# Performance work log

Hardware: AMD Instinct MI355X
Metric: run time of the kernel (lower is better)

Reference implementation:

```python
import math
import jax, jax.numpy as jnp
from jax import lax
import numpy as np

D_MODEL = 1024
BATCH = 4
SEQ = 4096
DEPTH = 2

GRID_W = 64
CTX_LEN = 256

ATTN_HEADS = 8
ATTN_KV_HEADS = 2
HEAD_DIM = 64
ATTN_REP = ATTN_HEADS // ATTN_KV_HEADS
ATTN_WIDTH = ATTN_HEADS * HEAD_DIM
KV_WIDTH = ATTN_KV_HEADS * HEAD_DIM
AXIS_ROT = HEAD_DIM // 2
ROPE_THETA = 10000.0
Q_BLOCK = 128

SSD_HEADS = 8
SSD_HEAD_DIM = 64
SSD_INNER = SSD_HEADS * SSD_HEAD_DIM
SSD_STATE = 64
SSD_GROUPS = 2
SSD_HPG = SSD_HEADS // SSD_GROUPS
SSD_GN = SSD_GROUPS * SSD_STATE
SSD_CONV = 3
SSD_CONV_DIM = SSD_INNER + 2 * SSD_GN
SSD_CHUNK = 128

SC_WIDTH = 512
SC_CONV = 3

N_BRANCH = 3

N_EXPERTS = 16
EXPERT_FF = 2048
CAPACITY_FACTOR = 2

ALPHA = (2 * DEPTH) ** 0.25
BETA = (8 * DEPTH) ** -0.25

N_MOD = 6
EPS = 1e-6

CTX_COLS = (KV_WIDTH, KV_WIDTH, SSD_CONV_DIM, 2 * SSD_HEADS)
LAT_COLS = (ATTN_WIDTH, SSD_INNER, SC_WIDTH, SC_WIDTH, SC_WIDTH, N_BRANCH * D_MODEL)
CTX_STATE_COLS = sum(CTX_COLS)
IN_COLS = CTX_STATE_COLS + sum(LAT_COLS)


def split_cols(p, sizes):
    return jnp.split(p, np.cumsum(sizes)[:-1].tolist(), axis=-1)


def layer_norm(x, g=None, b=None):
    xf = x.astype(jnp.float32)
    mu = jnp.mean(xf, axis=-1, keepdims=True)
    var = jnp.mean(jnp.square(xf - mu), axis=-1, keepdims=True)
    y = (xf - mu) * lax.rsqrt(var + EPS)
    if g is not None:
        y = y * g.astype(jnp.float32) + b.astype(jnp.float32)
    return y.astype(x.dtype)


def rms_norm(x, g):
    xf = x.astype(jnp.float32)
    y = xf * lax.rsqrt(jnp.mean(jnp.square(xf), axis=-1, keepdims=True) + EPS)
    return (y * g.astype(jnp.float32)).astype(x.dtype)


def modulate(x, shift, scale):
    return layer_norm(x) * (1.0 + scale) + shift


def dwconv_centred(u, w):
    k = w.shape[0]
    return lax.conv_general_dilated(
        u, w[:, None, :].astype(u.dtype), window_strides=(1,),
        padding=[(k // 2, k // 2)], dimension_numbers=('NWC', 'WIO', 'NWC'),
        feature_group_count=u.shape[-1])


def axial_rope(n):
    rows = n // GRID_W
    row = jnp.repeat(jnp.arange(rows), GRID_W).astype(jnp.float32)
    col = jnp.tile(jnp.arange(GRID_W), rows).astype(jnp.float32)
    inv = ROPE_THETA ** (-jnp.arange(0, AXIS_ROT, 2, dtype=jnp.float32) / AXIS_ROT)
    ang = jnp.stack([row[:, None] * inv, col[:, None] * inv], axis=1)
    return jnp.cos(ang), jnp.sin(ang)


def apply_rope(x, cos, sin):
    b, n, h, d = x.shape
    xa = x.reshape(b, n, h, 2, 2, AXIS_ROT // 2).astype(jnp.float32)
    x1, x2 = xa[..., 0, :], xa[..., 1, :]
    c, s = cos[None, :, None], sin[None, :, None]
    out = jnp.stack([x1 * c - x2 * s, x2 * c + x1 * s], axis=-2)
    return out.reshape(b, n, h, d).astype(x.dtype)


def attend(q, k, v):
    b, tq = q.shape[:2]
    qg = q.reshape(b, tq, ATTN_KV_HEADS, ATTN_REP, HEAD_DIM)
    s = jnp.einsum('bqgrd,bkgd->bgrqk', qg, k, preferred_element_type=jnp.float32) * (HEAD_DIM ** -0.5)
    p = jax.nn.softmax(s, axis=-1).astype(v.dtype)
    o = jnp.einsum('bgrqk,bkgd->bqgrd', p, v)
    return o.reshape(b, tq, ATTN_WIDTH)


def blocked_attention(q, k, v):
    b, n = q.shape[:2]
    nb = n // Q_BLOCK
    qb = q.reshape(b, nb, Q_BLOCK, ATTN_HEADS, HEAD_DIM).swapaxes(0, 1)
    ob = lax.map(lambda blk: attend(blk, k, v), qb)
    return ob.swapaxes(0, 1).reshape(b, n, ATTN_WIDTH)


def ssd_scan(xs, dt, a, bm, cm, h0):
    b, t, nh, hp = xs.shape
    L = SSD_CHUNK
    nc = t // L
    to_chunks = lambda u: u.reshape((b, nc, L) + u.shape[2:]).astype(jnp.float32)
    xc, dtc, bc, cc = to_chunks(xs), to_chunks(dt), to_chunks(bm), to_chunks(cm)
    acs = jnp.cumsum(dtc * a, axis=2)
    mask = jnp.tril(jnp.ones((L, L), dtype=bool))
    seg = acs[:, :, :, None, :] - acs[:, :, None, :, :]
    decay = jnp.exp(jnp.where(mask[:, :, None], seg, -jnp.inf))
    scores = jnp.einsum('bclhn,bcshn->bclsh', cc, bc) * decay
    y_diag = jnp.einsum('bclsh,bcsh,bcshp->bclhp', scores, dtc, xc)
    w_state = jnp.exp(acs[:, :, -1:, :] - acs) * dtc
    states = jnp.einsum('bclhn,bclh,bclhp->bchpn', bc, w_state, xc)
    chunk_decay = jnp.exp(acs[:, :, -1, :])

    def step(h, inp):
        st, dec = inp
        return dec[:, :, None, None] * h + st, h

    h_last, h_start = lax.scan(step, h0.astype(jnp.float32),
                               (jnp.moveaxis(states, 1, 0), jnp.moveaxis(chunk_decay, 1, 0)))
    h_start = jnp.moveaxis(h_start, 0, 1)
    y_off = jnp.einsum('bclhn,bchpn,bclh->bclhp', cc, h_start, jnp.exp(acs))
    return (y_diag + y_off).reshape(b, t, nh, hp), h_last


def ssd_bidirectional(xbc_raw, dt_raw, conv_w, conv_b, a_log, dt_bias, d_skip, h0_f, h0_b):
    b, t, _ = xbc_raw.shape
    xbc = jax.nn.silu(dwconv_centred(xbc_raw, conv_w) + conv_b)
    xs, bm, cm = split_cols(xbc, (SSD_INNER, SSD_GN, SSD_GN))
    xs = xs.reshape(b, t, SSD_HEADS, SSD_HEAD_DIM)
    bm = jnp.repeat(bm.reshape(b, t, SSD_GROUPS, SSD_STATE), SSD_HPG, axis=2)
    cm = jnp.repeat(cm.reshape(b, t, SSD_GROUPS, SSD_STATE), SSD_HPG, axis=2)
    dt = jax.nn.softplus(dt_raw.reshape(b, t, 2, SSD_HEADS).astype(jnp.float32)
                         + dt_bias.astype(jnp.float32))
    a = -jnp.exp(a_log.astype(jnp.float32))
    y_f, s_f = ssd_scan(xs, dt[:, :, 0], a[0], bm, cm, h0_f)
    flip = lambda u: jnp.flip(u, axis=1)
    y_b, s_b = ssd_scan(flip(xs), flip(dt[:, :, 1]), a[1], flip(bm), flip(cm), h0_b)
    y = y_f + flip(y_b) + d_skip.astype(jnp.float32)[:, None] * xs.astype(jnp.float32)
    return y.reshape(b, t, SSD_INNER).astype(xbc_raw.dtype), s_f, s_b


def merge_branches(ya, ys, yc, gate_cols, w_br_attn, w_br_ssd, w_br_conv, w_o):
    b, t = ya.shape[:2]
    g = jax.nn.sigmoid(gate_cols).reshape(b, t, N_BRANCH, D_MODEL)
    m = (g[:, :, 0] * (ya @ w_br_attn) + g[:, :, 1] * (ys @ w_br_ssd)
         + g[:, :, 2] * (yc @ w_br_conv))
    return m @ w_o


def token_mixer(h_ctx, h_lat, cos, sin, w_in, q_norm, k_norm, ssd_conv_w, ssd_conv_b,
                ssd_a_log, ssd_dt_bias, ssd_d, ssd_norm, sc_conv_w,
                w_br_attn, w_br_ssd, w_br_conv, w_o, need_ctx):
    b, n = h_lat.shape[:2]
    nctx = h_ctx.shape[1]
    if need_ctx:
        pc = split_cols(h_ctx @ w_in, CTX_COLS + LAT_COLS)
    else:
        pc = split_cols(h_ctx @ w_in[:, :CTX_STATE_COLS], CTX_COLS)
    k_c = rms_norm(pc[0].reshape(b, nctx, ATTN_KV_HEADS, HEAD_DIM), k_norm)
    v_c = pc[1].reshape(b, nctx, ATTN_KV_HEADS, HEAD_DIM)
    zeros_state = jnp.zeros((b, SSD_HEADS, SSD_HEAD_DIM, SSD_STATE), jnp.float32)
    ys_c, s_f, s_b = ssd_bidirectional(pc[2], pc[3], ssd_conv_w, ssd_conv_b, ssd_a_log,
                                       ssd_dt_bias, ssd_d, zeros_state, zeros_state)

    k_l, v_l, xbc_l, dt_l, q_l, z_l, scb_l, scc_l, scx_l, gate_l = split_cols(h_lat @ w_in, CTX_COLS + LAT_COLS)
    q_l = apply_rope(rms_norm(q_l.reshape(b, n, ATTN_HEADS, HEAD_DIM), q_norm), cos, sin)
    k_l = apply_rope(rms_norm(k_l.reshape(b, n, ATTN_KV_HEADS, HEAD_DIM), k_norm), cos, sin)
    keys = jnp.concatenate([k_c, k_l], axis=1)
    vals = jnp.concatenate([v_c, v_l.reshape(b, n, ATTN_KV_HEADS, HEAD_DIM)], axis=1)
    ya_l = blocked_attention(q_l, keys, vals)
    ys_l, _, _ = ssd_bidirectional(xbc_l, dt_l, ssd_conv_w, ssd_conv_b, ssd_a_log,
                                   ssd_dt_bias, ssd_d, s_f, s_b)
    ys_l = rms_norm(ys_l * jax.nn.silu(z_l), ssd_norm)
    yc_l = scb_l * dwconv_centred(scc_l * scx_l, sc_conv_w)
    out_l = merge_branches(ya_l, ys_l, yc_l, gate_l, w_br_attn, w_br_ssd, w_br_conv, w_o)

    out_c = None
    if need_ctx:
        q_c, z_c, scb_c, scc_c, scx_c, gate_c = pc[4:]
        q_c = rms_norm(q_c.reshape(b, nctx, ATTN_HEADS, HEAD_DIM), q_norm)
        ya_c = attend(q_c, k_c, v_c)
        ys_cg = rms_norm(ys_c * jax.nn.silu(z_c), ssd_norm)
        yc_c = scb_c * dwconv_centred(scc_c * scx_c, sc_conv_w)
        out_c = merge_branches(ya_c, ys_cg, yc_c, gate_c, w_br_attn, w_br_ssd, w_br_conv, w_o)
    return out_l, out_c


def ec_moe(h, w_router, w_gate, w_up, w_down):
    b, t, _ = h.shape
    cap = CAPACITY_FACTOR * t // N_EXPERTS
    aff = jax.nn.softmax((h @ w_router).astype(jnp.float32), axis=-1)
    top_aff, idx = lax.top_k(aff.swapaxes(1, 2), cap)
    bidx = jnp.arange(b)[:, None, None]
    xs = h[bidx, idx]
    hid = jax.nn.silu(jnp.einsum('becd,edf->becf', xs, w_gate)) * jnp.einsum('becd,edf->becf', xs, w_up)
    out = jnp.einsum('becf,efd->becd', hid, w_down) * top_aff[..., None].astype(h.dtype)
    return jnp.zeros_like(h).at[bidx, idx].add(out)


def setup_inputs(seed: int = 0) -> dict:
    key = jax.random.key(seed)
    ks = jax.random.split(key, 28)
    f32 = jnp.float32
    nrm = lambda k, shape, scale: scale * jax.random.normal(k, shape, f32)
    L, D = DEPTH, D_MODEL
    dt0 = jnp.exp(jax.random.uniform(ks[12], (L, 2, SSD_HEADS), f32,
                                     minval=math.log(1e-3), maxval=math.log(1e-1)))
    return {
        "x": nrm(ks[0], (BATCH, SEQ, D), 1.0),
        "c": nrm(ks[1], (BATCH, D), 1.0),
        "ctx": nrm(ks[2], (BATCH, CTX_LEN, D), 1.0),
        "c_ctx": nrm(ks[3], (D,), 1.0),
        "w_mod": nrm(ks[4], (L, D, N_MOD * D), 0.5 * D ** -0.5),
        "b_mod": nrm(ks[5], (L, N_MOD * D), 0.01),
        "w_in": nrm(ks[6], (L, D, IN_COLS), D ** -0.5),
        "q_norm": 1.0 + nrm(ks[7], (L, HEAD_DIM), 0.05),
        "k_norm": 1.0 + nrm(ks[8], (L, HEAD_DIM), 0.05),
        "ssd_conv_w": nrm(ks[9], (L, SSD_CONV, SSD_CONV_DIM), SSD_CONV ** -0.5),
        "ssd_conv_b": nrm(ks[10], (L, SSD_CONV_DIM), 0.01),
        "ssd_a_log": jnp.log(jax.random.uniform(ks[11], (L, 2, SSD_HEADS), f32, minval=1.0, maxval=16.0)),
        "ssd_dt_bias": dt0 + jnp.log(-jnp.expm1(-dt0)),
        "ssd_d": 1.0 + nrm(ks[13], (L, SSD_HEADS), 0.1),
        "ssd_norm": 1.0 + nrm(ks[14], (L, SSD_INNER), 0.05),
        "sc_conv_w": nrm(ks[15], (L, SC_CONV, SC_WIDTH), SC_CONV ** -0.5),
        "w_br_attn": nrm(ks[16], (L, ATTN_WIDTH, D), ATTN_WIDTH ** -0.5),
# ... rest of the reference not shown
```

## Files before the change

### kernel.hip

```cpp
#include <hip/hip_runtime.h>
#include <hip/hip_bf16.h>
#include <hip/hip_cooperative_groups.h>
#include <cstdio>
#include <cstdint>
namespace cg = cooperative_groups;

#define DI __device__ __forceinline__
#define LAS __attribute__((address_space(3)))
typedef unsigned short bf16_t;
typedef short bf16x8 __attribute__((ext_vector_type(8)));
typedef float f32x4 __attribute__((ext_vector_type(4)));
typedef float f32x2 __attribute__((ext_vector_type(2)));
typedef float f32x16 __attribute__((ext_vector_type(16)));
typedef unsigned u32x4 __attribute__((ext_vector_type(4)));
typedef unsigned u32x2 __attribute__((ext_vector_type(2)));

constexpr int DMODEL = 1024, NBATCH = 4, SEQL = 4096, CTXL = 256, TPB = SEQL + CTXL  , MR = NBATCH * TPB  ;
constexpr int NLAYER = 2, IN_COLS = 6672, NP = 6656;
constexpr int PK = 0, PV = 128, PXBC = 256, PQ = 1024, PZ = 1536, PSCB = 2048, PSCC = 2560, PSCX = 3072, PG = 3584;
constexpr int NEXP = 16, FF = 2048, ESTR = 2304  , NCH = 34  ;
constexpr float EPSF = 1e-6f;
constexpr float ALPHA_F = 1.4142135623730951f;
constexpr float QSCALE = 0.125f * 1.4426950408889634f;

constexpr size_t al256(size_t x) { return (x + 255) & ~(size_t)255; }
constexpr size_t WS_WIN = 0;
constexpr size_t WS_WBR = WS_WIN + al256((size_t)NLAYER * NP * 1024 * 2);
constexpr size_t WS_WO = WS_WBR + al256((size_t)NLAYER * 3 * 1024 * 512 * 2);
constexpr size_t WS_WGU = WS_WO + al256((size_t)NLAYER * 1024 * 1024 * 2);
constexpr size_t WS_WD = WS_WGU + al256((size_t)NLAYER * NEXP * 4096 * 1024 * 2);
constexpr size_t WS_XA = WS_WD + al256((size_t)NLAYER * NEXP * 1024 * 2048 * 2);
constexpr size_t WS_X1 = WS_XA + al256((size_t)MR * 1024 * 4);
constexpr size_t WS_H = WS_X1 + al256((size_t)MR * 1024 * 4);
constexpr size_t WS_PROJ = WS_H + al256((size_t)MR * 1024 * 2);
constexpr size_t WS_XS = WS_PROJ;
constexpr size_t WS_HID = WS_PROJ + al256((size_t)NEXP * ESTR * 1024 * 2);
constexpr size_t WS_Q = WS_PROJ + al256((size_t)MR * NP * 2);
constexpr size_t WS_K = WS_Q + al256((size_t)MR * 512 * 2);
constexpr size_t WS_V = WS_K + al256((size_t)MR * 128 * 2);
constexpr size_t WS_XBC = WS_V + al256((size_t)MR * 128 * 2);
constexpr size_t WS_YC = WS_XBC + al256((size_t)MR * 768 * 2);
constexpr size_t WS_YA = WS_YC + al256((size_t)MR * 512 * 2);
constexpr size_t WS_YS = WS_YA + al256((size_t)MR * 512 * 2);
constexpr size_t WS_YRAW = WS_YS + al256((size_t)MR * 512 * 2);
constexpr size_t WS_M = WS_YRAW + al256((size_t)MR * 512 * 2);
constexpr size_t WS_ST = WS_M + al256((size_t)MR * 1024 * 2);
constexpr size_t WS_DT = WS_ST + al256((size_t)2 * NBATCH * NCH * 8 * 4096 * 4);
constexpr size_t WS_ACS = WS_DT + al256((size_t)MR * 16 * 4);
constexpr size_t WS_AFF = WS_ACS + al256((size_t)MR * 16 * 4);
constexpr size_t WS_SLOT = WS_AFF + al256((size_t)MR * 16 * 4);
constexpr size_t WS_AFFSEL = WS_SLOT + al256((size_t)MR * 16 * 4);
constexpr size_t WS_MODV = WS_AFFSEL + al256((size_t)NEXP * ESTR * 4);
constexpr size_t WS_ROPE = WS_MODV + al256((size_t)NLAYER * 5 * 6144 * 4);
constexpr size_t WS_END = WS_ROPE + al256((size_t)64 * 16 * 2 * 4);
static_assert(WS_HID + (size_t)NEXP * ESTR * 2048 * 2 <= WS_Q, "MoE overlays fit inside PROJ");
static_assert(WS_END <= (size_t)1073741824, "workspace fits 1 GiB");

constexpr int LDS_BYTES = 147456;
constexpr int RING_BYTES = 131072;

struct Params {
    const float *x, *c, *ctx, *c_ctx, *w_mod, *b_mod, *w_in, *q_norm, *k_norm, *ssd_conv_w, *ssd_conv_b, *ssd_a_log, *ssd_dt_bias, *ssd_d, *ssd_norm, *sc_conv_w,
        *w_br_attn, *w_br_ssd, *w_br_conv, *w_o, *ln1_g, *ln1_b, *w_router, *w_exp_gate, *w_exp_up, *w_exp_down, *ln2_g, *ln2_b;
    float* out; unsigned char* ws; int ph_lo, ph_hi;
};

DI float wave_sum(float v) {
#pragma unroll
    for (int o = 1; o < 64; o <<= 1) v += __shfl_xor(v, o);
    return v;
}
DI int wave_sum_i(int v) {
#pragma unroll
    for (int o = 1; o < 64; o <<= 1) v += __shfl_xor(v, o);
    return v;
}
typedef __bf16 bf16x2_t __attribute__((ext_vector_type(2)));
DI unsigned pk2(float lo, float hi) { f32x2 v = {lo, hi}; bf16x2_t b = __builtin_convertvector(v, bf16x2_t); return __builtin_bit_cast(unsigned, b); }
DI float bflo(unsigned w) { return __uint_as_float(w << 16); }
DI float bfhi(unsigned w) { return __uint_as_float(w & 0xffff0000u); }
DI void unpack8(const u32x4 v, float (&f)[8]) { f[0] = bflo(v.x); f[1] = bfhi(v.x); f[2] = bflo(v.y); f[3] = bfhi(v.y); f[4] = bflo(v.z); f[5] = bfhi(v.z); f[6] = bflo(v.w); f[7] = bfhi(v.w); }
DI u32x4 pack8(const float (&f)[8]) { u32x4 o; o.x = pk2(f[0], f[1]); o.y = pk2(f[2], f[3]); o.z = pk2(f[4], f[5]); o.w = pk2(f[6], f[7]); return o; }
DI float sigmoidf_(float x) { return 1.f / (1.f + __expf(-x)); }
DI float siluf_(float x) { return x / (1.f + __expf(-x)); }
DI int crow(int r, int hi) { return (r & 3) + 8 * (r >> 2) + 4 * hi; }
DI void row_bp(int r, int& b, int& p) { b = r / TPB; p = r - b * TPB; }
DI const float* xsrc_row(const Params& P, int layer, int r) {
// ... 452 lines not shown
  #undef KRD
  #undef STEP
  #undef ENDW
  {auto rr=__builtin_amdgcn_permlane32_swap(__float_as_uint(l_reg),__float_as_uint(l_reg),false,false);l_reg=__uint_as_float(rr[0])+__uint_as_float(rr[1]);}
  if(hi==0)wsf[32+r32]=l_reg;asm volatile("s_waitcnt lgkmcnt(0)":::"memory");
  float rli[16];
  #pragma unroll
  for(int r=0;r<16;++r)rli[r]=__builtin_amdgcn_rcpf(wsf[32+crow(r,hi)]);
  bf16*Ow=O+(qrow0+wid*QBLK)*QP+h*D;
  { bf16*stg=(bf16*)(shm+LDS_OST)+wid*2048;
    #pragma unroll
    for(int r=0;r<16;++r){const int orow=crow(r,hi);
      #pragma unroll
      for(int d0=0;d0<2;++d0)stg[orow*64+d0*32+r32]=__float2bfloat16(o[d0][r]*rli[r]);}
    asm volatile("s_waitcnt lgkmcnt(0)":::"memory");
    #pragma unroll
    for(int i=0;i<4;++i){const int row=i*8+(lane>>3),ch=lane&7; const u32x4 v=*(const u32x4*)(stg+row*64+ch*8); ATTN_STORE16(Ow+(long)row*QP+ch*8,v);} }
  asm volatile("s_waitcnt lgkmcnt(0)\n\ts_barrier":::"memory");
  #undef DMA_K
  #undef DMA_V
  #undef CMASK
  #undef START
  #undef RESC
  #undef ROT
}

#undef SBAR
#undef WAIT_BAR
}

#define LDSW() asm volatile("s_waitcnt lgkmcnt(0)" ::: "memory")
#define MFMA32(a, b, c) __builtin_amdgcn_mfma_f32_32x32x16_bf16((a), (b), (c), 0, 0, 0)
struct Tctx { int tid, lane, wave, G, blk, gw, NGW; };
DI Tctx opaque_ctx(const Tctx& T0) { Tctx t = T0; asm volatile("" : "+v"(t.tid)); asm volatile("" : "+s"(t.blk));
    t.lane = t.tid & 63; t.wave = __builtin_amdgcn_readfirstlane(t.tid >> 6); t.gw = t.blk * 8 + t.wave; return t; }

DI void transpose_item64(const float* src, int ld, bf16_t* dst, int ldd, LAS float* scr, int lane) {
    f32x4 v[16];
#pragma unroll
    for (int j = 0; j < 16; ++j) v[j] = *(const f32x4*)(src + (size_t)(4 * j + (lane >> 4)) * ld + 4 * (lane & 15));
#pragma unroll
    for (int j = 0; j < 16; ++j) { LAS float* s = scr + (4 * j + (lane >> 4)) * 65 + 4 * (lane & 15); s[0] = v[j].x; s[1] = v[j].y; s[2] = v[j].z; s[3] = v[j].w; }
    LDSW();
    const int c = lane & 7;
#pragma unroll
    for (int j = 0; j < 8; ++j) { const int n = (lane >> 3) + 8 * j; const LAS float* s = scr + (8 * c) * 65 + n;
        u32x4 o; o.x = pk2(s[0], s[65]); o.y = pk2(s[130], s[195]); o.z = pk2(s[260], s[325]); o.w = pk2(s[390], s[455]);
        *(u32x4*)(dst + (size_t)n * ldd + 8 * c) = o; }
    LDSW();
}
DI void p0_convert(const Params& P, const Tctx& T0, unsigned char* lds) { const Tctx T = opaque_ctx(T0);
    LAS float* scr = (LAS float*)lds + T.wave * (64 * 65);
    bf16_t* WIN = (bf16_t*)(P.ws + WS_WIN); bf16_t* WBR = (bf16_t*)(P.ws + WS_WBR); bf16_t* WO = (bf16_t*)(P.ws + WS_WO); bf16_t* WGU = (bf16_t*)(P.ws + WS_WGU); bf16_t* WD = (bf16_t*)(P.ws + WS_WD);
    constexpr int I_IN = 16 * 104, I_BR = 8 * 16, I_O = 16 * 16, I_G = 16 * 32, I_D = 32 * 16;
    constexpr int PER_LAYER = I_IN + 3 * I_BR + I_O + NEXP * (2 * I_G + I_D);
    for (int it0 = T.gw; it0 < NLAYER * PER_LAYER; it0 += T.NGW) {
        const int l = it0 / PER_LAYER; int it = it0 - l * PER_LAYER;
        if (it < I_IN) { const int kb = it / 104, nb = it % 104; const int scol = nb * 64 + (nb >= 16 ? 16 : 0);
            transpose_item64(P.w_in + ((size_t)l * 1024 + kb * 64) * IN_COLS + scol, IN_COLS, WIN + ((size_t)l * NP + nb * 64) * 1024 + kb * 64, 1024, scr, T.lane); continue; }
        it -= I_IN;
        if (it < 3 * I_BR) { const int j = it / I_BR; it -= j * I_BR; const int kb = it / 16, nb = it % 16; const float* w = (j == 0) ? P.w_br_attn : (j == 1 ? P.w_br_ssd : P.w_br_conv);
            transpose_item64(w + ((size_t)l * 512 + kb * 64) * 1024 + nb * 64, 1024, WBR + (((size_t)l * 3 + j) * 1024 + nb * 64) * 512 + kb * 64, 512, scr, T.lane); continue; }
        it -= 3 * I_BR;
        if (it < I_O) { const int kb = it / 16, nb = it % 16;
            transpose_item64(P.w_o + ((size_t)l * 1024 + kb * 64) * 1024 + nb * 64, 1024, WO + ((size_t)l * 1024 + nb * 64) * 1024 + kb * 64, 1024, scr, T.lane); continue; }
        it -= I_O;
        const int e = it / (2 * I_G + I_D); it -= e * (2 * I_G + I_D);
        if (it < 2 * I_G) { const int up = it / I_G; it -= up * I_G; const int kb = it / 32, nb = it % 32; const float* w = up ? P.w_exp_up : P.w_exp_gate;
// ... 237 lines not shown
        for (int j = 0; j < 4; ++j) { const int s = 32 * j + r; acsf_s[j] = lacs[(hh * 2) * 128 + s]; acsb_s[j] = lacs[(hh * 2 + 1) * 128 + s];
            dtf_s[j] = DT[(size_t)(r0 + s) * 16 + h]; dtb_s[j] = DT[(size_t)(r0 + s) * 16 + 8 + h]; }
        const float Dh = P.ssd_d[layer * 8 + h];
        const bf16_t* Cg = XBC + (size_t)r0 * 768 + 640 + 64 * g; const bf16_t* Bg = XBC + (size_t)r0 * 768 + 512 + 64 * g;
#pragma unroll 1
        for (int lb = 0; lb < 2; ++lb) { const int l0 = 64 * half + 32 * lb;
            f32x16 gt[4];
#pragma unroll
            for (int j = 0; j < 4; ++j)
#pragma unroll
                for (int q = 0; q < 16; ++q) gt[j][q] = 0.f;
#pragma unroll
            for (int kk = 0; kk < 4; ++kk) { const bf16x8 af = *(const bf16x8*)(Cg + (size_t)(l0 + r) * 768 + 16 * kk + 8 * hb);
#pragma unroll
                for (int j = 0; j < 4; ++j) { const bf16x8 bfr = *(const bf16x8*)(Bg + (size_t)(32 * j + r) * 768 + 16 * kk + 8 * hb); gt[j] = MFMA32(af, bfr, gt[j]); } }
#pragma unroll
            for (int i = 0; i < 16; ++i) { const int lr = crow(i, hb), l = l0 + lr; const float af_l = lacs[(hh * 2) * 128 + l], ab_l = lacs[(hh * 2 + 1) * 128 + l];
#pragma unroll
                for (int j = 0; j < 4; ++j) { const int s = 32 * j + r;
                    const float argf = (s <= l) ? af_l - acsf_s[j] : -INFINITY, argb = (s >= l) ? ab_l - acsb_s[j] : -INFINITY;
                    const float wgt = __expf(argf) * dtf_s[j] + __expf(argb) * dtb_s[j];
                    const float val = gt[j][i] * wgt + (s == l ? Dh : 0.f);
                    Wst[lr * XT_LD + s] = (bf16_t)(pk2(val, 0.f) & 0xffff); } }
            LDSW();
            f32x16 y[2];
#pragma unroll
            for (int pt = 0; pt < 2; ++pt)
#pragma unroll
                for (int q = 0; q < 16; ++q) y[pt][q] = 0.f;
#pragma unroll 2
            for (int kk = 0; kk < 8; ++kk) { const bf16x8 af = *(const LAS bf16x8*)(Wst + r * XT_LD + 16 * kk + 8 * hb);
#pragma unroll
                for (int pt = 0; pt < 2; ++pt) { const bf16x8 bfr = *(const LAS bf16x8*)(XT + (64 * hh + 32 * pt + r) * XT_LD + 16 * kk + 8 * hb); y[pt] = MFMA32(af, bfr, y[pt]); } }
#pragma unroll
            for (int dd = 0; dd < 2; ++dd) { const float el = __expf(lacs[(hh * 2 + dd) * 128 + l0 + r]);
                const float* hs = ST + ((((size_t)dd * NBATCH + b) * NCH + c) * 8 + h) * 4096;
#pragma unroll
                for (int kk = 0; kk < 4; ++kk) { const bf16x8 af = scale8s(*(const u32x4*)(Cg + (size_t)(l0 + r) * 768 + 16 * kk + 8 * hb), el);
#pragma unroll
                    for (int pt = 0; pt < 2; ++pt) { const float* hp = hs + (32 * pt + r) * 64 + 16 * kk + 8 * hb; const f32x4 h0 = *(const f32x4*)hp, h1 = *(const f32x4*)(hp + 4);
                        u32x4 pkd; pkd.x = pk2(h0.x, h0.y); pkd.y = pk2(h0.z, h0.w); pkd.z = pk2(h1.x, h1.y); pkd.w = pk2(h1.z, h1.w);
                        y[pt] = MFMA32(af, __builtin_bit_cast(bf16x8, pkd), y[pt]); } } }
#pragma unroll
            for (int pt = 0; pt < 2; ++pt)
#pragma unroll
                for (int i = 0; i < 16; ++i) YRAW[(size_t)(r0 + l0 + crow(i, hb)) * 512 + h * 64 + 32 * pt + r] = (bf16_t)(pk2(y[pt][i], 0.f) & 0xffff);
            LDSW();
        }
        __syncthreads();
    }
}
DI void ys_finalize(const Params& P, const Tctx& T0, int layer) { const Tctx T = opaque_ctx(T0);
    const bf16_t* YRAW = (const bf16_t*)(P.ws + WS_YRAW); const bf16_t* PROJ = (const bf16_t*)(P.ws + WS_PROJ); bf16_t* YS = (bf16_t*)(P.ws + WS_YS);
    for (int r = T.gw; r < MR; r += T.NGW) {
        if (layer == 1 && (r % TPB) < CTXL) continue;
        float y[8], z[8]; unpack8(*(const u32x4*)(YRAW + (size_t)r * 512 + 8 * T.lane), y); unpack8(*(const u32x4*)(PROJ + (size_t)r * NP + PZ + 8 * T.lane), z);
        float ss = 0.f;
#pragma unroll
        for (int e = 0; e < 8; ++e) { y[e] *= siluf_(z[e]); ss += y[e] * y[e]; }
        const float rstd = rsqrtf(wave_sum(ss) * (1.f / 512.f) + EPSF); const float* nw = P.ssd_norm + layer * 512 + 8 * T.lane;
#pragma unroll
        for (int e = 0; e < 8; ++e) y[e] = y[e] * rstd * nw[e];
        *(u32x4*)(YS + (size_t)r * 512 + 8 * T.lane) = pack8(y);
    }
}

DI void p7_ln_router(const Params& P, const Tctx& T0, unsigned char* lds, int layer) { const Tctx T = opaque_ctx(T0);
// ... 74 lines not shown
                if (selm & (1u << j)) { const int slot = slotbase + (int)pos; SLOT[(size_t)r * 16 + e] = slot; AFFSEL[e * ESTR + slot] = __uint_as_float(key[j]); rows[pos] = r; ++pos; }
                else SLOT[(size_t)r * 16 + e] = -1; } }
        __syncthreads();
        for (int s = T.wave; s < k; s += 8) { const int r = rows[s]; const u32x4* src = (const u32x4*)(H + (size_t)r * DMODEL); u32x4* dst = (u32x4*)(XS + ((size_t)e * ESTR + slotbase + s) * DMODEL);
            dst[T.lane] = src[T.lane]; dst[T.lane + 64] = src[T.lane + 64]; }
        __syncthreads();
    }
}

DI void p11_combine(const Params& P, const Tctx& T0, int layer) { const Tctx T = opaque_ctx(T0);
    const float* X1 = (const float*)(P.ws + WS_X1); const int* SLOT = (const int*)(P.ws + WS_SLOT); const bf16_t* Y = (const bf16_t*)(P.ws + WS_XS);
    const float* modv = (const float*)(P.ws + WS_MODV) + (size_t)layer * 5 * 6144; float* XA = (float*)(P.ws + WS_XA);
    const float* g2 = P.ln2_g + layer * 1024; const float* b2 = P.ln2_b + layer * 1024;
    for (int r = T.gw; r < MR; r += T.NGW) {
        int b, p; row_bp(r, b, p); if (layer == 1 && p < CTXL) continue; const int mrow = p < CTXL ? 4 : b;
        f32x4 v[4], acc[4]; load_row(X1 + (size_t)r * DMODEL, T.lane, v);
#pragma unroll
        for (int j = 0; j < 4; ++j) acc[j] = (f32x4){0.f, 0.f, 0.f, 0.f};
        const int sl = SLOT[(size_t)r * 16 + (T.lane & 15)];
        for (int e = 0; e < 16; ++e) { const int s = __shfl(sl, e); if (s >= 0) { const bf16_t* yr = Y + ((size_t)e * ESTR + s) * DMODEL;
#pragma unroll
                for (int j = 0; j < 4; ++j) { const u32x2 w = *((const u32x2*)yr + T.lane + 64 * j); acc[j].x += bflo(w.x); acc[j].y += bfhi(w.x); acc[j].z += bflo(w.y); acc[j].w += bfhi(w.y); } } }
        const float* m5 = modv + (size_t)mrow * 6144 + 5 * 1024;
#pragma unroll
        for (int j = 0; j < 4; ++j) v[j] = v[j] * ALPHA_F + *((const f32x4*)m5 + T.lane + 64 * j) * acc[j];
        ln_norm(v);
#pragma unroll
        for (int j = 0; j < 4; ++j) v[j] = v[j] * *((const f32x4*)g2 + T.lane + 64 * j) + *((const f32x4*)b2 + T.lane + 64 * j);
        float* dst = (layer == 0) ? XA + (size_t)r * DMODEL : P.out + ((size_t)b * SEQL + (p - CTXL)) * DMODEL;
        store_row(dst, T.lane, v);
    }
}

__global__ void __launch_bounds__(512, 2) fwd_mega(Params P_unused_) {
    const Params& P = *(const Params*)(const __attribute__((address_space(4))) Params*)__builtin_amdgcn_kernarg_segment_ptr();
    extern __shared__ __attribute__((aligned(16))) unsigned char lds[];
    cg::grid_group grid = cg::this_grid();
    Tctx T; T.tid = threadIdx.x; T.lane = T.tid & 63; T.wave = __builtin_amdgcn_readfirstlane(T.tid >> 6); T.G = gridDim.x; T.blk = blockIdx.x; T.gw = T.blk * 8 + T.wave; T.NGW = T.G * 8;
    PG8_LAS unsigned char* ldsl = (PG8_LAS unsigned char*)lds;
    int ph = 0;
#ifndef ONLY
#define ONLY -1
#endif
#define EN(k) (ONLY < 0 || ONLY == (k))
#define PHASE_BEGIN if (ph >= P.ph_lo && ph < P.ph_hi) {
#define PHASE_END(dosync_) if ((dosync_) && ph + 1 < P.ph_hi) grid.sync(); } ++ph;

    PHASE_BEGIN if constexpr (EN(0)) {
        if (T.blk < 192) p0_modv(P, T, lds, T.blk);
        if (T.blk == T.G - 1) p0_rope(P, T);
        p0_convert(P, T, lds);
    } PHASE_END(true)

    for (int layer = 0; layer < NLAYER; ++layer) {
#define WIN ((const bf16_t*)(P.ws + WS_WIN) + (size_t)layer * NP * 1024)
#define WBR ((const bf16_t*)(P.ws + WS_WBR) + (size_t)layer * 3 * 1024 * 512)
#define WO ((const bf16_t*)(P.ws + WS_WO) + (size_t)layer * 1024 * 1024)
#define WGU ((const bf16_t*)(P.ws + WS_WGU) + (size_t)layer * NEXP * 4096 * 1024)
#define WD ((const bf16_t*)(P.ws + WS_WD) + (size_t)layer * NEXP * 1024 * 2048)
#define modv ((const float*)(P.ws + WS_MODV) + (size_t)layer * 5 * 6144)
        const bool skipc = layer == NLAYER - 1;
        PHASE_BEGIN if constexpr (EN(1)) { p1_modulate(P, T, lds, layer); } PHASE_END(true)
        PHASE_BEGIN if constexpr (EN(2)) {
            pg8::SchedInProj S; S.A = (const char*)(P.ws + WS_H); S.Bt = (const char*)WIN; S.G = T.G; S.c = T.blk;
            pg8::EpiStoreBf16 E{(bf16_t*)(P.ws + WS_PROJ), NP};
            pg8::gemm_phase<pg8::EpiStoreBf16, pg8::SchedInProj, true, true>(ldsl, 1024, S, E);
        } PHASE_END(true)
        PHASE_BEGIN if constexpr (EN(3)) { p3_post(P, T, layer); } PHASE_END(true)
        PHASE_BEGIN if constexpr (EN(4)) { ssd_a(P, T, lds, layer); } PHASE_END(true)
        PHASE_BEGIN if constexpr (EN(5)) { ssd_b(P, T); } PHASE_END(true)
        PHASE_BEGIN if constexpr (EN(6)) { ssd_c(P, T, lds, layer); } PHASE_END(true)
        PHASE_BEGIN if constexpr (EN(7)) {
            ys_finalize(P, T, layer);
            const attn_body::bf16* Qf = (const attn_body::bf16*)(P.ws + WS_Q); const attn_body::bf16* Kf = (const attn_body::bf16*)(P.ws + WS_K); const attn_body::bf16* Vf = (const attn_body::bf16*)(P.ws + WS_V);
            attn_body::bf16* YA = (attn_body::bf16*)(P.ws + WS_YA);
            __syncthreads();
            const int nu = skipc ? 512 : 544;
            for (int u = T.blk; u < nu; u += T.G) {
                long q0, k0; int nt, h;
                if (u < 512) { const int b = u >> 7, qb = u & 15; h = (u >> 4) & 7; q0 = (long)b * TPB + CTXL + qb * 256; k0 = (long)b * TPB; nt = TPB / 64; }
                else { const int v = u - 512, b = v >> 3; h = v & 7; q0 = (long)b * TPB; k0 = q0; nt = CTXL / 64; }
                attn_body::attn_unit<8>(q0, k0, nt, h, h >> 2, Qf, Kf, Vf, YA, (char*)lds); }
        } PHASE_END(true)
        PHASE_BEGIN if constexpr (EN(8)) {
            pg8::SchedTok<3> S; S.A0 = (const char*)(P.ws + WS_YA); S.A1 = (const char*)(P.ws + WS_YS); S.A2 = (const char*)(P.ws + WS_YC); S.Bt = (const char*)WBR; S.KA = 512;
            S.ntile = skipc ? 256 : 272; S.skip_ctx = skipc; S.G = T.G; S.c = T.blk;
            pg8::EpiMerge E{(const bf16_t*)(P.ws + WS_PROJ), (bf16_t*)(P.ws + WS_M)};
            pg8::gemm_phase<pg8::EpiMerge, pg8::SchedTok<3>, true, true>(ldsl, 512, S, E);
        } PHASE_END(true)
        PHASE_BEGIN if constexpr (EN(9)) {
            pg8::SchedTok<1> S; S.A0 = (const char*)(P.ws + WS_M); S.A1 = S.A0; S.A2 = S.A0; S.Bt = (const char*)WO; S.KA = 1024;
            S.ntile = skipc ? 256 : 272; S.skip_ctx = skipc; S.G = T.G; S.c = T.blk;
            pg8::EpiWo E{P.x, P.ctx, (const float*)(P.ws + WS_XA), layer, modv, (float*)(P.ws + WS_X1)};
            pg8::gemm_phase<pg8::EpiWo, pg8::SchedTok<1>, true, true>(ldsl, 1024, S, E);
        } PHASE_END(true)
        PHASE_BEGIN if constexpr (EN(10)) { p7_ln_router(P, T, lds, layer); } PHASE_END(true)
        PHASE_BEGIN if constexpr (EN(11)) { p8_topk(P, T, lds, layer); } PHASE_END(true)
        PHASE_BEGIN if constexpr (EN(12)) {
            pg8::SchedExp S; S.A = (const char*)(P.ws + WS_XS); S.Bt = (const char*)WGU; S.KA = 1024; S.NMT = skipc ? 8 : 9; S.NPN = 16; S.OCW = 128; S.G = T.G; S.c = T.blk;
            pg8::EpiGU E{(bf16_t*)(P.ws + WS_HID)};
            pg8::gemm_phase<pg8::EpiGU, pg8::SchedExp, true, true>(ldsl, 1024, S, E);
        } PHASE_END(true)
        PHASE_BEGIN if constexpr (EN(13)) {
            pg8::SchedExp S; S.A = (const char*)(P.ws + WS_HID); S.Bt = (const char*)WD; S.KA = 2048; S.NMT = skipc ? 8 : 9; S.NPN = 4; S.OCW = 256; S.G = T.G; S.c = T.blk;
            pg8::EpiDown E{(bf16_t*)(P.ws + WS_XS), (const float*)(P.ws + WS_AFFSEL)};
            pg8::gemm_phase<pg8::EpiDown, pg8::SchedExp, true, true>(ldsl, 2048, S, E);
        } PHASE_END(true)
        PHASE_BEGIN if constexpr (EN(14)) { p11_combine(P, T, layer); } PHASE_END(true)
    }
}

constexpr int N_PHASES = 1 + NLAYER * 14;

extern "C" void kernel_launch(void* const* d_in, const int* in_sizes, int n_in, void* d_out, int out_size, void* d_ws, size_t ws_size, hipStream_t stream) {
    static int grid = 0;
    if (grid == 0) {
        if (n_in != 28 || ws_size < WS_END) { fprintf(stderr, "kernel_launch: unexpected n_in %d / ws %zu (need %zu)\n", n_in, ws_size, (size_t)WS_END); grid = -1; return; }
        int dev = 0, cus = 0, per_cu = 0;
        (void)hipGetDevice(&dev); (void)hipDeviceGetAttribute(&cus, hipDeviceAttributeMultiprocessorCount, dev);
        (void)hipFuncSetAttribute((const void*)fwd_mega, hipFuncAttributeMaxDynamicSharedMemorySize, LDS_BYTES);
        (void)hipOccupancyMaxActiveBlocksPerMultiprocessor(&per_cu, (const void*)fwd_mega, 512, LDS_BYTES);
        if (per_cu < 1) { fprintf(stderr, "kernel_launch: occupancy query says %d blocks/CU\n", per_cu); per_cu = 1; }
        grid = cus * per_cu;
    }
    if (grid < 0) return;
    Params p{};
    const float** f = (const float**)&p;
    for (int i = 0; i < 28; ++i) f[i] = (const float*)d_in[i];
    p.out = (float*)d_out; p.ws = (unsigned char*)d_ws;
#ifndef MK_SPLIT
    p.ph_lo = 0; p.ph_hi = N_PHASES;
    void* args[] = {&p};
    hipError_t e = hipLaunchCooperativeKernel((const void*)fwd_mega, dim3(grid), dim3(512), args, LDS_BYTES, stream);
    if (e != hipSuccess) fprintf(stderr, "cooperative launch failed: %s (grid %d)\n", hipGetErrorString(e), grid);
#else
    for (int ph = 0; ph < N_PHASES; ++ph) { p.ph_lo = ph; p.ph_hi = ph + 1; void* args[] = {&p};
        hipError_t e = hipLaunchCooperativeKernel((const void*)fwd_mega, dim3(grid), dim3(512), args, LDS_BYTES, stream);
        if (e != hipSuccess) { fprintf(stderr, "launch %d failed: %s\n", ph, hipGetErrorString(e)); break; } }
#endif
}
```

Before: 4.106 ms.

## Replace cooperative grid.sync with hierarchical per-XCD atomic barrier between phases

Swaps the cooperative-groups grid barrier between the 28 phases for a custom two-level barrier: blocks first sync within their XCD through a per-XCD counter, then one leader per XCD syncs on a global counter. The phases are unrolled into a templated per-layer function, with opaque-register tricks to keep scalar state from being rematerialised. The aim is to cut cross-die barrier latency in the persistent megakernel, and the SSD state loop is also left un-unrolled to save registers. The barrier relies on relaxed atomics plus explicit fences and has a spin timeout, so any ordering mistake could cause races or a silently broken barrier.

```diff
diff --git a/kernel.hip b/kernel.hip
--- a/kernel.hip
+++ b/kernel.hip
@@ -52,7 +52,8 @@
 constexpr size_t WS_AFFSEL = WS_SLOT + al256((size_t)MR * 16 * 4);
 constexpr size_t WS_MODV = WS_AFFSEL + al256((size_t)NEXP * ESTR * 4);
 constexpr size_t WS_ROPE = WS_MODV + al256((size_t)NLAYER * 5 * 6144 * 4);
-constexpr size_t WS_END = WS_ROPE + al256((size_t)64 * 16 * 2 * 4);
+constexpr size_t WS_BAR = WS_ROPE + al256((size_t)64 * 16 * 2 * 4);
+constexpr size_t WS_END = WS_BAR + 16384;
 static_assert(WS_HID + (size_t)NEXP * ESTR * 2048 * 2 <= WS_Q, "MoE overlays fit inside PROJ");
 static_assert(WS_END <= (size_t)1073741824, "workspace fits 1 GiB");
 
@@ -571,8 +572,8 @@
 #define LDSW() asm volatile("s_waitcnt lgkmcnt(0)" ::: "memory")
 #define MFMA32(a, b, c) __builtin_amdgcn_mfma_f32_32x32x16_bf16((a), (b), (c), 0, 0, 0)
 struct Tctx { int tid, lane, wave, G, blk, gw, NGW; };
-DI Tctx opaque_ctx(const Tctx& T0) { Tctx t = T0; asm volatile("" : "+v"(t.tid)); asm volatile("" : "+s"(t.blk));
-    t.lane = t.tid & 63; t.wave = __builtin_amdgcn_readfirstlane(t.tid >> 6); t.gw = t.blk * 8 + t.wave; return t; }
+DI Tctx opaque_ctx(const Tctx& T0) { Tctx t = T0; asm volatile("" : "+v"(t.tid)); asm volatile("" : "+s"(t.blk)); asm volatile("" : "+s"(t.G));
+    t.NGW = t.G * 8; t.lane = t.tid & 63; t.wave = __builtin_amdgcn_readfirstlane(t.tid >> 6); t.gw = t.blk * 8 + t.wave; return t; }
 
 DI void transpose_item64(const float* src, int ld, bf16_t* dst, int ldd, LAS float* scr, int lane) {
     f32x4 v[16];
@@ -876,7 +877,7 @@
             for (int kk = 0; kk < 8; ++kk) { const bf16x8 af = *(const LAS bf16x8*)(Wst + r * XT_LD + 16 * kk + 8 * hb);
 #pragma unroll
                 for (int pt = 0; pt < 2; ++pt) { const bf16x8 bfr = *(const LAS bf16x8*)(XT + (64 * hh + 32 * pt + r) * XT_LD + 16 * kk + 8 * hb); y[pt] = MFMA32(af, bfr, y[pt]); } }
-#pragma unroll
+#pragma unroll 1
             for (int dd = 0; dd < 2; ++dd) { const float el = __expf(lacs[(hh * 2 + dd) * 128 + l0 + r]);
                 const float* hs = ST + ((((size_t)dd * NBATCH + b) * NCH + c) * 8 + h) * 4096;
 #pragma unroll
@@ -1017,45 +1018,119 @@
     }
 }
 
-__global__ void __launch_bounds__(512, 2) fwd_mega(Params P_unused_) {
-    const Params& P = *(const Params*)(const __attribute__((address_space(4))) Params*)__builtin_amdgcn_kernarg_segment_ptr();
-    extern __shared__ __attribute__((aligned(16))) unsigned char lds[];
-    cg::grid_group grid = cg::this_grid();
-    Tctx T; T.tid = threadIdx.x; T.lane = T.tid & 63; T.wave = __builtin_amdgcn_readfirstlane(T.tid >> 6); T.G = gridDim.x; T.blk = blockIdx.x; T.gw = T.blk * 8 + T.wave; T.NGW = T.G * 8;
-    PG8_LAS unsigned char* ldsl = (PG8_LAS unsigned char*)lds;
-    int ph = 0;
-#ifndef ONLY
-#define ONLY -1
+#define RLX_AGENT __ATOMIC_RELAXED, __HIP_MEMORY_SCOPE_AGENT
+#define XB_TMO      128
+#define XB_XCNT(j)  (256  + 64 * (j))
+#define XB_XSUB(j)  (1280 + 64 * (j))
+#define XB_XGEN(j)  (2304 + 64 * (j))
+#define XB_TOP      3328
+#define XB_TOPGEN   3392
+#define XCD_BAR_WORDS 3456
+#define XB_SPIN_CAP (1u << 18)
+
+__device__ __forceinline__ unsigned xb_ld(unsigned* p)              { return __hip_atomic_load(p, __ATOMIC_RELAXED, __HIP_MEMORY_SCOPE_AGENT); }
+__device__ __forceinline__ unsigned xb_add(unsigned* p, unsigned v) { return __hip_atomic_fetch_add(p, v, __ATOMIC_RELAXED, __HIP_MEMORY_SCOPE_AGENT); }
+__device__ __forceinline__ unsigned xb_xcc_id() { return (unsigned)__builtin_amdgcn_s_getreg((3 << 11) | 20) & 0xFu; }
+#define XB_SPIN(cond, bar) do { unsigned _sp = 0; while (cond) { __builtin_amdgcn_s_sleep(1); \
+    if ((++_sp & 255u) == 0u) { if (xb_ld(&(bar)[XB_TMO])) break; if (_sp > XB_SPIN_CAP) { atomicAdd(&(bar)[XB_TMO], 1u); break; } } } } while (0)
+
+struct XcdBarrier {
+    unsigned* bar; unsigned x;
+    volatile LAS unsigned* st;
+};
+
+__device__ __forceinline__ XcdBarrier xcd_barrier_post(unsigned* bar, volatile LAS unsigned* st) {
+    XcdBarrier b; b.bar = bar; b.x = xb_xcc_id(); b.st = st;
+    if (threadIdx.x == 0) (void)xb_add(&bar[XB_XCNT(b.x)], 1u);
+    return b;
+}
+__device__ __forceinline__ void xcd_barrier_complete(unsigned* bar, unsigned x, unsigned& nloc, unsigned& nx) {
+    const unsigned G = gridDim.x * gridDim.y * gridDim.z;
+    unsigned sum, cnt, mine, sp = 0u;
+    for (;;) {
+        sum = 0u; cnt = 0u; mine = 0u;
+#pragma unroll
+        for (unsigned j = 0; j < 16; ++j) { const unsigned c = xb_ld(&bar[XB_XCNT(j)]); sum += c; cnt += (c > 0u) ? 1u : 0u; mine = (j == x) ? c : mine; }
+        if (sum == G) break;
+        __builtin_amdgcn_s_sleep(1);
+        if ((++sp & 255u) == 0u) { if (xb_ld(&bar[XB_TMO])) break; if (sp > XB_SPIN_CAP) { atomicAdd(&bar[XB_TMO], 1u); break; } }
+    }
+    nloc = mine > 0u ? mine : 1u; nx = cnt > 0u ? cnt : 1u;
+}
+
+__device__ __forceinline__ void xcd_barrier(const XcdBarrier& b) {
+    asm volatile("s_waitcnt vmcnt(0)" ::: "memory");
+    __syncthreads();
+    if (threadIdx.x == 0) {
+        unsigned* bar = b.bar;
+        __builtin_amdgcn_s_waitcnt(0);
+        unsigned nloc = b.st[0], nx = b.st[1];
+        if (nloc == 0u) { xcd_barrier_complete(bar, b.x, nloc, nx); b.st[0] = nloc; b.st[1] = nx; }
+        const unsigned old = xb_add(&bar[XB_XSUB(b.x)], 1u);
+        const unsigned gen = old / nloc;
+        if (old + 1u == (gen + 1u) * nloc) {
+            __builtin_amdgcn_fence(__ATOMIC_RELEASE, "agent");
+            asm volatile("s_waitcnt vmcnt(0)" ::: "memory");
+            const unsigned og = xb_add(&bar[XB_TOP], 1u);
+            const unsigned tg = og / nx;
+            if (og + 1u == (tg + 1u) * nx) xb_add(&bar[XB_TOPGEN], 1u);
+            else XB_SPIN(xb_ld(&bar[XB_TOPGEN]) == tg, bar);
+            __builtin_amdgcn_fence(__ATOMIC_ACQUIRE, "agent");
+            xb_add(&bar[XB_XGEN(b.x)], 1u);
+            asm volatile("s_waitcnt vmcnt(0)" ::: "memory");
+        } else {
+            XB_SPIN(xb_ld(&bar[XB_XGEN(b.x)]) == gen, bar);
+            __builtin_amdgcn_fence(__ATOMIC_ACQUIRE, "agent");
+            asm volatile("s_waitcnt vmcnt(0)" ::: "memory");
+        }
+    }
+    __syncthreads();
+}
+
+
+#ifndef REP_MASK
+#define REP_MASK 0
 #endif
-#define EN(k) (ONLY < 0 || ONLY == (k))
-#define PHASE_BEGIN if (ph >= P.ph_lo && ph < P.ph_hi) {
-#define PHASE_END(dosync_) if ((dosync_) && ph + 1 < P.ph_hi) grid.sync(); } ++ph;
-
-    PHASE_BEGIN if constexpr (EN(0)) {
-        if (T.blk < 192) p0_modv(P, T, lds, T.blk);
-        if (T.blk == T.G - 1) p0_rope(P, T);
-        p0_convert(P, T, lds);
-    } PHASE_END(true)
-
-    for (int layer = 0; layer < NLAYER; ++layer) {
+#ifndef EXTRA_SYNC
+#define EXTRA_SYNC 0
+#endif
 #define WIN ((const bf16_t*)(P.ws + WS_WIN) + (size_t)layer * NP * 1024)
 #define WBR ((const bf16_t*)(P.ws + WS_WBR) + (size_t)layer * 3 * 1024 * 512)
 #define WO ((const bf16_t*)(P.ws + WS_WO) + (size_t)layer * 1024 * 1024)
 #define WGU ((const bf16_t*)(P.ws + WS_WGU) + (size_t)layer * NEXP * 4096 * 1024)
 #define WD ((const bf16_t*)(P.ws + WS_WD) + (size_t)layer * NEXP * 1024 * 2048)
 #define modv ((const float*)(P.ws + WS_MODV) + (size_t)layer * 5 * 6144)
-        const bool skipc = layer == NLAYER - 1;
-        PHASE_BEGIN if constexpr (EN(1)) { p1_modulate(P, T, lds, layer); } PHASE_END(true)
-        PHASE_BEGIN if constexpr (EN(2)) {
+typedef const __attribute__((address_space(4))) Params* KParams;
+#define SEAM(last_) do { if (!(last_)) { XcdBarrier bar = bar0; asm volatile("" : "+s"(bar.bar)); xcd_barrier(bar); for (int xs_ = 0; xs_ < EXTRA_SYNC; ++xs_) xcd_barrier(bar); } } while (0)
+template <int layer> DI void run_layer(KParams Pk, const Tctx& T0, unsigned char* lds, PG8_LAS unsigned char* ldsl, const XcdBarrier& bar0) {
+    constexpr bool skipc = layer == NLAYER - 1;
+    for (int rep_ = 0; rep_ <= ((REP_MASK >> 1) & 1); ++rep_) { KParams Pq = Pk; asm volatile("" : "+s"(Pq)); const Params& P = *(const Params*)Pq; const Tctx T = opaque_ctx(T0);
+            p1_modulate(P, T, lds, layer);
+    }
+    SEAM(layer == NLAYER - 1 && 1 == 14);
+    for (int rep_ = 0; rep_ <= ((REP_MASK >> 2) & 1); ++rep_) { KParams Pq = Pk; asm volatile("" : "+s"(Pq)); const Params& P = *(const Params*)Pq; const Tctx T = opaque_ctx(T0);
             pg8::SchedInProj S; S.A = (const char*)(P.ws + WS_H); S.Bt = (const char*)WIN; S.G = T.G; S.c = T.blk;
             pg8::EpiStoreBf16 E{(bf16_t*)(P.ws + WS_PROJ), NP};
             pg8::gemm_phase<pg8::EpiStoreBf16, pg8::SchedInProj, true, true>(ldsl, 1024, S, E);
-        } PHASE_END(true)
-        PHASE_BEGIN if constexpr (EN(3)) { p3_post(P, T, layer); } PHASE_END(true)
-        PHASE_BEGIN if constexpr (EN(4)) { ssd_a(P, T, lds, layer); } PHASE_END(true)
-        PHASE_BEGIN if constexpr (EN(5)) { ssd_b(P, T); } PHASE_END(true)
-        PHASE_BEGIN if constexpr (EN(6)) { ssd_c(P, T, lds, layer); } PHASE_END(true)
-        PHASE_BEGIN if constexpr (EN(7)) {
+    }
+    SEAM(layer == NLAYER - 1 && 2 == 14);
+    for (int rep_ = 0; rep_ <= ((REP_MASK >> 3) & 1); ++rep_) { KParams Pq = Pk; asm volatile("" : "+s"(Pq)); const Params& P = *(const Params*)Pq; const Tctx T = opaque_ctx(T0);
+            p3_post(P, T, layer);
+    }
+    SEAM(layer == NLAYER - 1 && 3 == 14);
+    for (int rep_ = 0; rep_ <= ((REP_MASK >> 4) & 1); ++rep_) { KParams Pq = Pk; asm volatile("" : "+s"(Pq)); const Params& P = *(const Params*)Pq; const Tctx T = opaque_ctx(T0);
+            ssd_a(P, T, lds, layer);
+    }
+    SEAM(layer == NLAYER - 1 && 4 == 14);
+    for (int rep_ = 0; rep_ <= ((REP_MASK >> 5) & 1); ++rep_) { KParams Pq = Pk; asm volatile("" : "+s"(Pq)); const Params& P = *(const Params*)Pq; const Tctx T = opaque_ctx(T0);
+            ssd_b(P, T);
+    }
+    SEAM(layer == NLAYER - 1 && 5 == 14);
+    for (int rep_ = 0; rep_ <= ((REP_MASK >> 6) & 1); ++rep_) { KParams Pq = Pk; asm volatile("" : "+s"(Pq)); const Params& P = *(const Params*)Pq; const Tctx T = opaque_ctx(T0);
+            ssd_c(P, T, lds, layer);
+    }
+    SEAM(layer == NLAYER - 1 && 6 == 14);
+    for (int rep_ = 0; rep_ <= ((REP_MASK >> 7) & 1); ++rep_) { KParams Pq = Pk; asm volatile("" : "+s"(Pq)); const Params& P = *(const Params*)Pq; const Tctx T = opaque_ctx(T0);
             ys_finalize(P, T, layer);
             const attn_body::bf16* Qf = (const attn_body::bf16*)(P.ws + WS_Q); const attn_body::bf16* Kf = (const attn_body::bf16*)(P.ws + WS_K); const attn_body::bf16* Vf = (const attn_body::bf16*)(P.ws + WS_V);
             attn_body::bf16* YA = (attn_body::bf16*)(P.ws + WS_YA);
@@ -1066,33 +1141,68 @@
                 if (u < 512) { const int b = u >> 7, qb = u & 15; h = (u >> 4) & 7; q0 = (long)b * TPB + CTXL + qb * 256; k0 = (long)b * TPB; nt = TPB / 64; }
                 else { const int v = u - 512, b = v >> 3; h = v & 7; q0 = (long)b * TPB; k0 = q0; nt = CTXL / 64; }
                 attn_body::attn_unit<8>(q0, k0, nt, h, h >> 2, Qf, Kf, Vf, YA, (char*)lds); }
-        } PHASE_END(true)
-        PHASE_BEGIN if constexpr (EN(8)) {
+    }
+    SEAM(layer == NLAYER - 1 && 7 == 14);
+    for (int rep_ = 0; rep_ <= ((REP_MASK >> 8) & 1); ++rep_) { KParams Pq = Pk; asm volatile("" : "+s"(Pq)); const Params& P = *(const Params*)Pq; const Tctx T = opaque_ctx(T0);
             pg8::SchedTok<3> S; S.A0 = (const char*)(P.ws + WS_YA); S.A1 = (const char*)(P.ws + WS_YS); S.A2 = (const char*)(P.ws + WS_YC); S.Bt = (const char*)WBR; S.KA = 512;
             S.ntile = skipc ? 256 : 272; S.skip_ctx = skipc; S.G = T.G; S.c = T.blk;
             pg8::EpiMerge E{(const bf16_t*)(P.ws + WS_PROJ), (bf16_t*)(P.ws + WS_M)};
             pg8::gemm_phase<pg8::EpiMerge, pg8::SchedTok<3>, true, true>(ldsl, 512, S, E);
-        } PHASE_END(true)
-        PHASE_BEGIN if constexpr (EN(9)) {
+    }
+    SEAM(layer == NLAYER - 1 && 8 == 14);
+    for (int rep_ = 0; rep_ <= ((REP_MASK >> 9) & 1); ++rep_) { KParams Pq = Pk; asm volatile("" : "+s"(Pq)); const Params& P = *(const Params*)Pq; const Tctx T = opaque_ctx(T0);
             pg8::SchedTok<1> S; S.A0 = (const char*)(P.ws + WS_M); S.A1 = S.A0; S.A2 = S.A0; S.Bt = (const char*)WO; S.KA = 1024;
             S.ntile = skipc ? 256 : 272; S.skip_ctx = skipc; S.G = T.G; S.c = T.blk;
             pg8::EpiWo E{P.x, P.ctx, (const float*)(P.ws + WS_XA), layer, modv, (float*)(P.ws + WS_X1)};
             pg8::gemm_phase<pg8::EpiWo, pg8::SchedTok<1>, true, true>(ldsl, 1024, S, E);
-        } PHASE_END(true)
-        PHASE_BEGIN if constexpr (EN(10)) { p7_ln_router(P, T, lds, layer); } PHASE_END(true)
-        PHASE_BEGIN if constexpr (EN(11)) { p8_topk(P, T, lds, layer); } PHASE_END(true)
-        PHASE_BEGIN if constexpr (EN(12)) {
+    }
+    SEAM(layer == NLAYER - 1 && 9 == 14);
+    for (int rep_ = 0; rep_ <= ((REP_MASK >> 10) & 1); ++rep_) { KParams Pq = Pk; asm volatile("" : "+s"(Pq)); const Params& P = *(const Params*)Pq; const Tctx T = opaque_ctx(T0);
+            p7_ln_router(P, T, lds, layer);
+    }
+    SEAM(layer == NLAYER - 1 && 10 == 14);
+    for (int rep_ = 0; rep_ <= ((REP_MASK >> 11) & 1); ++rep_) { KParams Pq = Pk; asm volatile("" : "+s"(Pq)); const Params& P = *(const Params*)Pq; const Tctx T = opaque_ctx(T0);
+            p8_topk(P, T, lds, layer);
+    }
+    SEAM(layer == NLAYER - 1 && 11 == 14);
+    for (int rep_ = 0; rep_ <= ((REP_MASK >> 12) & 1); ++rep_) { KParams Pq = Pk; asm volatile("" : "+s"(Pq)); const Params& P = *(const Params*)Pq; const Tctx T = opaque_ctx(T0);
             pg8::SchedExp S; S.A = (const char*)(P.ws + WS_XS); S.Bt = (const char*)WGU; S.KA = 1024; S.NMT = skipc ? 8 : 9; S.NPN = 16; S.OCW = 128; S.G = T.G; S.c = T.blk;
             pg8::EpiGU E{(bf16_t*)(P.ws + WS_HID)};
             pg8::gemm_phase<pg8::EpiGU, pg8::SchedExp, true, true>(ldsl, 1024, S, E);
-        } PHASE_END(true)
-        PHASE_BEGIN if constexpr (EN(13)) {
+    }
+    SEAM(layer == NLAYER - 1 && 12 == 14);
+    for (int rep_ = 0; rep_ <= ((REP_MASK >> 13) & 1); ++rep_) { KParams Pq = Pk; asm volatile("" : "+s"(Pq)); const Params& P = *(const Params*)Pq; const Tctx T = opaque_ctx(T0);
             pg8::SchedExp S; S.A = (const char*)(P.ws + WS_HID); S.Bt = (const char*)WD; S.KA = 2048; S.NMT = skipc ? 8 : 9; S.NPN = 4; S.OCW = 256; S.G = T.G; S.c = T.blk;
             pg8::EpiDown E{(bf16_t*)(P.ws + WS_XS), (const float*)(P.ws + WS_AFFSEL)};
             pg8::gemm_phase<pg8::EpiDown, pg8::SchedExp, true, true>(ldsl, 2048, S, E);
-        } PHASE_END(true)
-        PHASE_BEGIN if constexpr (EN(14)) { p11_combine(P, T, layer); } PHASE_END(true)
-    }
+    }
+    SEAM(layer == NLAYER - 1 && 13 == 14);
+    for (int rep_ = 0; rep_ <= ((REP_MASK >> 14) & 1); ++rep_) { KParams Pq = Pk; asm volatile("" : "+s"(Pq)); const Params& P = *(const Params*)Pq; const Tctx T = opaque_ctx(T0);
+            p11_combine(P, T, layer);
+    }
+    SEAM(layer == NLAYER - 1 && 14 == 14);
+}
+
+__global__ void __launch_bounds__(512, 2) fwd_mega(Params P_unused_) {
+    const __attribute__((address_space(4))) Params* Pk = (const __attribute__((address_space(4))) Params*)__builtin_amdgcn_kernarg_segment_ptr();
+    const Params& P = *(const Params*)Pk;
+    extern __shared__ __attribute__((aligned(16))) unsigned char lds[];
+    cg::grid_group grid = cg::this_grid();
+    Tctx T0; { Tctx& T = T0; T.tid = threadIdx.x; T.lane = T.tid & 63; T.wave = __builtin_amdgcn_readfirstlane(T.tid >> 6); T.G = gridDim.x; T.blk = blockIdx.x; T.gw = T.blk * 8 + T.wave; T.NGW = T.G * 8; }
+    const Tctx& T = T0;
+    PG8_LAS unsigned char* ldsl = (PG8_LAS unsigned char*)lds;
+    volatile LAS unsigned* MISC = (volatile LAS unsigned*)(ldsl + (LDS_BYTES - 256));
+    if (T.tid < 64) MISC[T.tid] = 0u;
+    unsigned* barw = (unsigned*)(P.ws + WS_BAR);
+    if (T.blk == 0) for (int i = T.tid; i < XCD_BAR_WORDS; i += 512) barw[i] = 0u;
+    __syncthreads();
+    if (T.blk < 192) p0_modv(P, T, lds, T.blk);
+    if (T.blk == T.G - 1) p0_rope(P, T);
+    p0_convert(P, T, lds);
+    grid.sync();
+    const XcdBarrier bar0 = xcd_barrier_post(barw, MISC + 8);
+    run_layer<0>(Pk, T0, lds, ldsl, bar0);
+    run_layer<1>(Pk, T0, lds, ldsl, bar0);
 }
 
 constexpr int N_PHASES = 1 + NLAYER * 14;
@@ -1113,14 +1223,8 @@
     const float** f = (const float**)&p;
     for (int i = 0; i < 28; ++i) f[i] = (const float*)d_in[i];
     p.out = (float*)d_out; p.ws = (unsigned char*)d_ws;
-#ifndef MK_SPLIT
-    p.ph_lo = 0; p.ph_hi = N_PHASES;
+    p.ph_lo = 0; p.ph_hi = 0;
     void* args[] = {&p};
     hipError_t e = hipLaunchCooperativeKernel((const void*)fwd_mega, dim3(grid), dim3(512), args, LDS_BYTES, stream);
     if (e != hipSuccess) fprintf(stderr, "cooperative launch failed: %s (grid %d)\n", hipGetErrorString(e), grid);
-#else
-    for (int ph = 0; ph < N_PHASES; ++ph) { p.ph_lo = ph; p.ph_hi = ph + 1; void* args[] = {&p};
-        hipError_t e = hipLaunchCooperativeKernel((const void*)fwd_mega, dim3(grid), dim3(512), args, LDS_BYTES, stream);
-        if (e != hipSuccess) { fprintf(stderr, "launch %d failed: %s\n", ph, hipGetErrorString(e)); break; } }
-#endif
-}
+}
```

Measured after the change: 3.361 ms. 18.1% less time.
